# Kernel tuning notes

Hardware: AMD Instinct MI355X
Metric: run time of the kernel (lower is better)

Reference implementation:

```python
import jax, jax.numpy as jnp
from jax import lax
import numpy as np

D_MODEL = 1024
BATCH = 8
SEQ = 4096
DEPTH = 2
DEC_BATCH = 4
DEC_SEQ = 8192

HEAD_DIM = 64
N_ATTN_HEADS = 8
ATTN_WIDTH = N_ATTN_HEADS * HEAD_DIM
DILATED_PATTERNS = ((128, 1), (512, 4), (2048, 16))
ROT_DIM = HEAD_DIM // 4
ROPE_THETA = 500000.0
N_DN_HEADS = 4
DN_HEAD_DIM = 128
DN_WIDTH = N_DN_HEADS * DN_HEAD_DIM
CHUNK = 64
CONV_K = 5
D_FF = 2816
IN_WIDTH = 3 * ATTN_WIDTH + 4 * DN_WIDTH + 4 * N_DN_HEADS
MIX_WIDTH = ATTN_WIDTH + DN_WIDTH
N_MOD = 9
EPS = 1e-6


def _rmsnorm(x, w):
    xf = x.astype(jnp.float32)
    y = xf * lax.rsqrt(jnp.mean(xf * xf, axis=-1, keepdims=True) + EPS)
    return (y * w.astype(jnp.float32)).astype(x.dtype)


def _l2norm(x):
    return x * lax.rsqrt(jnp.sum(x * x, axis=-1, keepdims=True) + EPS)


def _partial_rope(x):
    S = x.shape[1]
    half = ROT_DIM // 2
    inv = ROPE_THETA ** (-jnp.arange(half, dtype=jnp.float32) / half)
    ang = jnp.arange(S, dtype=jnp.float32)[:, None] * inv[None, :]
    cos = jnp.cos(ang)[None, :, None, :]
    sin = jnp.sin(ang)[None, :, None, :]
    xr = x[..., :ROT_DIM].astype(jnp.float32)
    x1, x2 = xr[..., :half], xr[..., half:]
    rot = jnp.concatenate([x1 * cos - x2 * sin, x2 * cos + x1 * sin], axis=-1).astype(x.dtype)
    return jnp.concatenate([rot, x[..., ROT_DIM:]], axis=-1)


def _dilated_window_attn(q, k, v, dilation, radius):
    B, S, H, Dh = q.shape
    L = S // dilation
    G = B * dilation

    def to_sub(t):
        return t.reshape(B, L, dilation, H, Dh).transpose(0, 2, 1, 3, 4).reshape(G, L, H, Dh)

    qs, ks, vs = to_sub(q), to_sub(k), to_sub(v)
    nb = -(-L // radius)
    Lp = nb * radius
    qb = jnp.pad(qs, ((0, 0), (0, Lp - L), (0, 0), (0, 0))).reshape(G, nb, radius, H, Dh)

    def kblocks(t):
        tp = jnp.pad(t, ((0, 0), (radius, Lp - L + radius), (0, 0), (0, 0))).reshape(G, nb + 2, radius, H, Dh)
        return jnp.concatenate([tp[:, :-2], tp[:, 1:-1], tp[:, 2:]], axis=2)

    kb, vb = kblocks(ks), kblocks(vs)
    qpos = np.arange(nb)[:, None] * radius + np.arange(radius)[None, :]
    kpos = np.arange(nb)[:, None] * radius - radius + np.arange(3 * radius)[None, :]
    valid = ((kpos[:, None, :] >= 0) & (kpos[:, None, :] < L)
             & (np.abs(qpos[:, :, None] - kpos[:, None, :]) <= radius))

    scores = jnp.einsum('gnqhd,gnkhd->gnhqk', qb, kb).astype(jnp.float32) * (Dh ** -0.5)
    scores = jnp.where(valid[None, :, None], scores, -1e30)
    m = jnp.max(scores, axis=-1, keepdims=True)
    p = jnp.exp(scores - m)
    denom = jnp.sum(p, axis=-1, keepdims=True)
    o = jnp.einsum('gnhqk,gnkhd->gnhqd', p, vb.astype(jnp.float32)) / denom
    lse = (m + jnp.log(denom))[..., 0]

    o = o.transpose(0, 1, 3, 2, 4).reshape(G, Lp, H, Dh)[:, :L]
    o = o.reshape(B, dilation, L, H, Dh).transpose(0, 2, 1, 3, 4).reshape(B, S, H, Dh)
    lse = lse.transpose(0, 1, 3, 2).reshape(G, Lp, H)[:, :L]
    lse = lse.reshape(B, dilation, L, H).transpose(0, 2, 1, 3).reshape(B, S, H)
    return o, lse


def _short_conv(x, w):
    S = x.shape[1]
    pad = CONV_K // 2
    xp = jnp.pad(x, ((0, 0), (pad, pad), (0, 0)))
    y = xp[:, 0:S] * w[0]
    for j in range(1, CONV_K):
        y = y + xp[:, j:j + S] * w[j]
    return jax.nn.silu(y)


def _gated_delta_chunked(q, k, v, g, beta):
    B, S, H, Dk = q.shape
    Dv = v.shape[-1]
    N = S // CHUNK

    def chunks(t):
        return t.reshape(B, N, CHUNK, H, t.shape[-1]).transpose(1, 0, 3, 2, 4)

    qc, kc, vc = chunks(q), chunks(k), chunks(v)
    gc = jnp.cumsum(g.reshape(B, N, CHUNK, H).transpose(1, 0, 3, 2), axis=-1)
    bc = beta.reshape(B, N, CHUNK, H).transpose(1, 0, 3, 2)
    lower = np.tril(np.ones((CHUNK, CHUNK), dtype=bool))
    strict = np.tril(np.ones((CHUNK, CHUNK), dtype=bool), -1)
    decay = jnp.exp(jnp.where(lower, gc[..., :, None] - gc[..., None, :], -jnp.inf))
    kbeta = kc * bc[..., None]
    A = jnp.where(strict, jnp.einsum('nbhid,nbhjd->nbhij', kbeta, kc) * decay, 0.0)
    eye = jnp.eye(CHUNK, dtype=jnp.float32)
    T = lax.linalg.triangular_solve(eye + A, jnp.broadcast_to(eye, A.shape), left_side=True, lower=True)
    u = T @ (vc * bc[..., None])
    w = T @ (kbeta * jnp.exp(gc)[..., None])
    qk = jnp.einsum('nbhid,nbhjd->nbhij', qc, kc) * decay

    def step(state, xs):
        q_i, k_i, u_i, w_i, qk_i, g_i = xs
        v_new = u_i - w_i @ state
        o = (q_i * jnp.exp(g_i)[..., None]) @ state + qk_i @ v_new
        g_last = g_i[..., -1]
        k_dec = k_i * jnp.exp(g_last[..., None] - g_i)[..., None]
        state = state * jnp.exp(g_last)[..., None, None] + jnp.einsum('bhcd,bhce->bhde', k_dec, v_new)
        return state, o

    state0 = jnp.zeros((B, H, Dk, Dv), jnp.float32)
    _, o = lax.scan(step, state0, (qc, kc, u, w, qk, gc))
    return o.transpose(1, 0, 3, 2, 4).reshape(B, S, H, Dv)


def _mixer(h, w_in, conv_w, a_log, dt_bias, dn_norm, w_out):
    B, S, _ = h.shape
    proj = h @ w_in
    aq, ak, av, dn_qkv, z, a, b = jnp.split(
        proj, [ATTN_WIDTH, 2 * ATTN_WIDTH, 3 * ATTN_WIDTH, 3 * ATTN_WIDTH + 3 * DN_WIDTH,
               3 * ATTN_WIDTH + 4 * DN_WIDTH, 3 * ATTN_WIDTH + 4 * DN_WIDTH + 2 * N_DN_HEADS], axis=-1)

    aq = _partial_rope(aq.reshape(B, S, N_ATTN_HEADS, HEAD_DIM))
    ak = _partial_rope(ak.reshape(B, S, N_ATTN_HEADS, HEAD_DIM))
    av = av.reshape(B, S, N_ATTN_HEADS, HEAD_DIM)
    outs, lses = [], []
    for window, dil in DILATED_PATTERNS:
        o_g, lse_g = _dilated_window_attn(aq, ak, av, dil, window // (2 * dil))
        outs.append(o_g)
        lses.append(lse_g)
    wts = jax.nn.softmax(jnp.stack(lses, axis=0), axis=0)
    attn = jnp.sum(wts[..., None] * jnp.stack(outs, axis=0), axis=0)
    attn = attn.reshape(B, S, ATTN_WIDTH).astype(h.dtype)

    qkv = _short_conv(dn_qkv, conv_w).astype(jnp.float32)
    dq, dk, dv = jnp.split(qkv, 3, axis=-1)
    dq = _l2norm(dq.reshape(B, S, N_DN_HEADS, DN_HEAD_DIM)) * (DN_HEAD_DIM ** -0.5)
    dk = _l2norm(dk.reshape(B, S, N_DN_HEADS, DN_HEAD_DIM))
    dv = dv.reshape(B, S, N_DN_HEADS, DN_HEAD_DIM)
    a = a.astype(jnp.float32).reshape(B, S, 2, N_DN_HEADS)
    g = -jnp.exp(a_log.astype(jnp.float32)) * jax.nn.softplus(a + dt_bias.astype(jnp.float32))
    beta = jax.nn.sigmoid(b.astype(jnp.float32).reshape(B, S, 2, N_DN_HEADS))
    o_f = _gated_delta_chunked(dq, dk, dv, g[:, :, 0], beta[:, :, 0])
    flip = lambda t: jnp.flip(t, axis=1)
    o_b = flip(_gated_delta_chunked(flip(dq), flip(dk), flip(dv), flip(g[:, :, 1]), flip(beta[:, :, 1])))
    o = o_f + o_b
    zf = z.astype(jnp.float32).reshape(B, S, N_DN_HEADS, DN_HEAD_DIM)
    o = o * lax.rsqrt(jnp.mean(o * o, axis=-1, keepdims=True) + EPS) * dn_norm.astype(jnp.float32) * jax.nn.silu(zf)
    dn = o.reshape(B, S, DN_WIDTH).astype(h.dtype)

    return jnp.concatenate([attn, dn], axis=-1) @ w_out


def _swiglu(h, w_gate, w_up, w_down):
    return (jax.nn.silu(h @ w_gate) * (h @ w_up)) @ w_down


def _trunk(x, c, ada_w, ada_b, norm_ffn1, ffn1_w_gate, ffn1_w_up, ffn1_w_down, norm_mix, w_in, conv_w,
           a_log, dt_bias, dn_norm, w_out, norm_ffn2, ffn2_w_gate, ffn2_w_up, ffn2_w_down, norm_final):
    sc = jax.nn.silu(c)
    for l in range(DEPTH):
        mod = (sc @ ada_w[l] + ada_b[l])[:, None, :]
        sh1, sc1, gt1, sh2, sc2, gt2, sh3, sc3, gt3 = jnp.split(mod, N_MOD, axis=-1)
        h = _rmsnorm(x, norm_ffn1[l]) * (1 + sc1) + sh1
        x = x + 0.5 * gt1 * _swiglu(h, ffn1_w_gate[l], ffn1_w_up[l], ffn1_w_down[l])
        h = _rmsnorm(x, norm_mix[l]) * (1 + sc2) + sh2
        x = x + gt2 * _mixer(h, w_in[l], conv_w[l], a_log[l], dt_bias[l], dn_norm[l], w_out[l])
        h = _rmsnorm(x, norm_ffn2[l]) * (1 + sc3) + sh3
        x = x + 0.5 * gt3 * _swiglu(h, ffn2_w_gate[l], ffn2_w_up[l], ffn2_w_down[l])
    return _rmsnorm(x, norm_final)


def setup_inputs(seed: int = 0) -> dict:
    key = jax.random.key(seed)
    ks = jax.random.split(key, 24)
    f32 = jnp.float32
    D, F = D_MODEL, D_FF
    nrm = lambda k, shape, scale: jax.random.normal(k, shape, f32) * scale
    gain = lambda k, shape: 1.0 + 0.02 * jax.random.normal(k, shape, f32)
    dt = jnp.exp(jax.random.uniform(ks[13], (DEPTH, 2, N_DN_HEADS), f32, np.log(1e-3), np.log(1e-1)))
    return {
        "x_prompt": nrm(ks[0], (BATCH, SEQ, D), 1.0),
        "x_sample": nrm(ks[1], (DEC_BATCH, DEC_SEQ, D), 1.0),
        "c_prompt": nrm(ks[2], (BATCH, D), 1.0),
        "c_sample": nrm(ks[3], (DEC_BATCH, D), 1.0),
        "ada_w": nrm(ks[4], (DEPTH, D, N_MOD * D), D ** -0.5),
        "ada_b": nrm(ks[5], (DEPTH, N_MOD * D), 0.02),
        "norm_ffn1": gain(ks[6], (DEPTH, D)),
        "ffn1_w_gate": nrm(ks[7], (DEPTH, D, F), D ** -0.5),
        "ffn1_w_up": nrm(ks[8], (DEPTH, D, F), D ** -0.5),
        "ffn1_w_down": nrm(ks[9], (DEPTH, F, D), F ** -0.5),
        "norm_mix": gain(ks[10], (DEPTH, D)),
        "w_in": nrm(ks[11], (DEPTH, D, IN_WIDTH), D ** -0.5),
        "conv_w": nrm(ks[12], (DEPTH, CONV_K, 3 * DN_WIDTH), CONV_K ** -0.5),
        "a_log": jnp.log(jax.random.uniform(ks[14], (DEPTH, 2, N_DN_HEADS), f32, 1.0, 16.0)),
        "dt_bias": dt + jnp.log(-jnp.expm1(-dt)),
        "dn_norm": gain(ks[15], (DEPTH, DN_HEAD_DIM)),
        "w_out": nrm(ks[16], (DEPTH, MIX_WIDTH, D), MIX_WIDTH ** -0.5),
        "norm_ffn2": gain(ks[17], (DEPTH, D)),
        "ffn2_w_gate": nrm(ks[18], (DEPTH, D, F), D ** -0.5),
        "ffn2_w_up": nrm(ks[19], (DEPTH, D, F), D ** -0.5),
        "ffn2_w_down": nrm(ks[20], (DEPTH, F, D), F ** -0.5),
        "norm_final": gain(ks[21], (D,)),
    }


def reference(x_prompt, x_sample, c_prompt, c_sample, ada_w, ada_b, norm_ffn1, ffn1_w_gate, ffn1_w_up,
              ffn1_w_down, norm_mix, w_in, conv_w, a_log, dt_bias, dn_norm, w_out, norm_ffn2, ffn2_w_gate,
              ffn2_w_up, ffn2_w_down, norm_final):
    y_prompt = _trunk(x_prompt, c_prompt, ada_w, ada_b, norm_ffn1, ffn1_w_gate, ffn1_w_up, ffn1_w_down,
                      norm_mix, w_in, conv_w, a_log, dt_bias, dn_norm, w_out, norm_ffn2, ffn2_w_gate,
                      ffn2_w_up, ffn2_w_down, norm_final)
    y_sample = _trunk(x_sample, c_sample, ada_w, ada_b, norm_ffn1, ffn1_w_gate, ffn1_w_up, ffn1_w_down,
                      norm_mix, w_in, conv_w, a_log, dt_bias, dn_norm, w_out, norm_ffn2, ffn2_w_gate,
                      ffn2_w_up, ffn2_w_down, norm_final)
    return (y_prompt, y_sample)
```

## Files before the change

kernel.hip:

```cpp
#include <hip/hip_runtime.h>
#include <hip/hip_cooperative_groups.h>
#include <cstdio>
#include <cstdint>
namespace cg = cooperative_groups;
namespace pg8 {
#define PG8_LAS __attribute__((address_space(3)))
typedef unsigned short bf16_t;
typedef short bf16x8 __attribute__((ext_vector_type(8)));
typedef float f32x4 __attribute__((ext_vector_type(4)));
typedef unsigned u32x4 __attribute__((ext_vector_type(4)));
constexpr int BM = 256, BK = 64, HALF = 128, HTB = HALF * BK * 2  , STAGE_BYTES = 8 * HTB, NXCD = 8, WGM = 8;

__host__ __device__ __forceinline__ int lds_byte(int r, int c) { const int st = (r >> 4) * 2 + (c >> 5), rr = r & 15, cc = c & 31, ob = rr * 64 + cc * 2; return st * 1024 + (ob ^ (((ob >> 9) & 1) << 5)); }
__host__ __device__ __forceinline__ void stage_rc(int b, int& R, int& C) { const int st = b / 1024, sb = b % 1024, swz = sb ^ (((sb >> 9) & 1) << 5); R = (st >> 1) * 16 + swz / 64; C = (st & 1) * 32 + (swz % 64) / 2; }
__host__ __device__ __forceinline__ int perm32(int rho) { const int n = rho >> 4, i = rho & 15; return 8 * (i >> 2) + 4 * n + (i & 3); }

struct Unit { int pm, pn; };
struct Gemm { const bf16_t* A; const bf16_t* Bt; int M, N, K; };

struct StaticOrder {
    int nM, nN, nwg, G, c;
    __host__ __device__ void init(int M, int N, int G_, int c_) { nM = M / BM; nN = N / BM; nwg = nM * nN; G = G_; c = c_; }
    __host__ __device__ bool next(int i, Unit& u) const {
        const long L = (long)i * G + c; if (L >= nwg) return false;
// ... 163 lines not shown
            const bool last = (t == nt - 2);
            const char* a1 = cA + (size_t)(t + 1) * kstep;
            const char* a2 = last ? nA : cA + (size_t)(t + 2) * kstep; const char* b2 = last ? nB : cB + (size_t)(t + 2) * kstep;
            const char* a3 = a2 + kstep; const char* b3 = b2 + kstep;
            if (last && has_next) S.a_ready(nxt);
            if constexpr (SP2) {
            PG8_LDB(B0, 0, 0); PG8_LDB(B1, 0, 1); PG8_SCHED; PG8_LDA(At, 0, 0); PG8_STAGE(PG8_SA(1, 1), a1 + hstep, voffA);
            PG8_WAIT_V(8); PG8_WAIT_L(0); PG8_BAR; PG8_MMA(0, 0, At, B0); PG8_MMA(0, 1, At, B1); PG8_BAR; PG8_SCHED;
            PG8_LDA(At, 0, 1); PG8_STAGE(PG8_SB(0, 0), b2, voffB); PG8_STAGE(PG8_SB(0, 1), b2 + hstep, voffB); PG8_STAGE(PG8_SA(0, 0), a2, voffA);
            PG8_WAIT_V(8); PG8_WAIT_L(0); PG8_BAR; PG8_MMA(1, 0, At, B0); PG8_MMA(1, 1, At, B1); PG8_BAR; PG8_SCHED;
            PG8_LDB(B0, 1, 0); PG8_LDB(B1, 1, 1); PG8_SCHED; PG8_LDA(At, 1, 0); PG8_STAGE(PG8_SA(0, 1), a2 + hstep, voffA);
            PG8_WAIT_V(8); PG8_WAIT_L(0); PG8_BAR; PG8_MMA(0, 0, At, B0); PG8_MMA(0, 1, At, B1); PG8_BAR; PG8_SCHED;
            PG8_LDA(At, 1, 1); PG8_STAGE(PG8_SB(1, 0), b3, voffB); PG8_STAGE(PG8_SB(1, 1), b3 + hstep, voffB); PG8_STAGE(PG8_SA(1, 0), a3, voffA);
            PG8_WAIT_V(8); PG8_WAIT_L(0); PG8_BAR; PG8_MMA(1, 0, At, B0); PG8_MMA(1, 1, At, B1); PG8_BAR; PG8_SCHED;
            } else {
            PG8_LDB(B0, 0, 0); PG8_SCHED; PG8_LDA(At, 0, 0); PG8_STAGE(PG8_SA(1, 1), a1 + hstep, voffA);
            PG8_WAIT_L(8); PG8_BAR; PG8_WAIT_L(0); PG8_MMA(0, 0, At, B0); PG8_BAR; PG8_SCHED;
            PG8_LDB(B1, 0, 1); PG8_STAGE(PG8_SB(0, 0), b2, voffB);
            PG8_BAR; PG8_WAIT_L(0); PG8_MMA(0, 1, At, B1); PG8_BAR;
            PG8_LDA(At, 0, 1); PG8_STAGE(PG8_SA(0, 0), a2, voffA);
            PG8_BAR; PG8_WAIT_L(0); PG8_MMA(1, 0, At, B0); PG8_BAR; PG8_SCHED;
            PG8_STAGE(PG8_SB(0, 1), b2 + hstep, voffB);
            PG8_WAIT_V(6); PG8_BAR; PG8_MMA(1, 1, At, B1); PG8_BAR;
            PG8_LDB(B0, 1, 0); PG8_SCHED; PG8_LDA(At, 1, 0); PG8_STAGE(PG8_SA(0, 1), a2 + hstep, voffA);
            PG8_WAIT_L(8); PG8_BAR; PG8_WAIT_L(0); PG8_MMA(0, 0, At, B0); PG8_BAR; PG8_SCHED;
            PG8_LDB(B1, 1, 1); PG8_STAGE(PG8_SB(1, 0), b3, voffB);
            PG8_BAR; PG8_WAIT_L(0); PG8_MMA(0, 1, At, B1); PG8_BAR;
            PG8_LDA(At, 1, 1); PG8_STAGE(PG8_SA(1, 0), a3, voffA);
            PG8_BAR; PG8_WAIT_L(0); PG8_MMA(1, 0, At, B0); PG8_BAR; PG8_SCHED;
            PG8_STAGE(PG8_SB(1, 1), b3 + hstep, voffB);
            PG8_WAIT_V(6); PG8_BAR; PG8_MMA(1, 1, At, B1); PG8_BAR;
            }
        }
        if constexpr (ALIGN_EPI) { if (wr == 0) PG8_BAR; }
        if constexpr (!Epi::AFTER_DRAIN) { E(acc, cur, wr, wc, fr, fq); S.done(cur); }
        if (!has_next) break;
#pragma unroll
        for (int a = 0; a < 2; ++a)
#pragma unroll
            for (int b = 0; b < 2; ++b)
#pragma unroll
                for (int m = 0; m < 4; ++m)
#pragma unroll
                    for (int n = 0; n < 2; ++n) acc[a][b][m][n] = (f32x4){0.f, 0.f, 0.f, 0.f};
        cur = nxt; cA = nA; cB = nB; ++ui;
        if constexpr (ALIGN_EPI) { if (wr == 1) PG8_BAR; }
    }
    PG8_WAIT_V(0);
    if constexpr (!ALIGN_EPI) { if (wr == 0) PG8_BAR; }
    PG8_BAR;
    if constexpr (Epi::AFTER_DRAIN) { E.fused(acc, cur, wr, wc, fr, fq, lds, wid, lane); S.done(cur); }
#undef PG8_SA
#undef PG8_SB
#undef PG8_STAGE
#undef PG8_LDA
#undef PG8_LDB
#undef PG8_MMA
#undef PG8_WAIT_V
#undef PG8_WAIT_L
#undef PG8_BAR
#undef PG8_SCHED
}
}

#define LAS __attribute__((address_space(3)))
typedef unsigned short bf16;
typedef short bf16x8 __attribute__((ext_vector_type(8)));
typedef short s16x4 __attribute__((ext_vector_type(4)));
typedef float f32x4 __attribute__((ext_vector_type(4)));
typedef unsigned v4u __attribute__((ext_vector_type(4)));
typedef unsigned v2u __attribute__((ext_vector_type(2)));
#define MFMA16(a, b, c) __builtin_amdgcn_mfma_f32_16x16x32_bf16((a), (b), (c), 0, 0, 0)
#define CAT8(lo, hi) __builtin_shufflevector((lo), (hi), 0, 1, 2, 3, 4, 5, 6, 7)
#define LDS_WAIT() asm volatile("s_waitcnt lgkmcnt(0)" ::: "memory")

constexpr int D = 1024, FF = 2816, MH = 32768, NPROJ = 3840, INW = 3600;
constexpr float EPS = 1e-6f;
constexpr size_t MiB = 1u << 20;
constexpr size_t WS_MOD = 1 * MiB, WS_ROPE = 2 * MiB;
constexpr size_t WS_WGU1 = 4 * MiB, WS_WD1 = 15 * MiB, WS_WIN = 15 * MiB + 5632 * 1024, WS_WOUT = 28 * MiB, WS_WGU2 = 30 * MiB, WS_WD2 = 41 * MiB;
constexpr size_t WS_H = 48 * MiB, WS_DQ = 48 * MiB, WS_DK = 80 * MiB, WS_DV = 112 * MiB, WS_OF = 80 * MiB, WS_OB = 112 * MiB;
constexpr size_t WS_ACT = 112 * MiB, WS_PA = 144 * MiB, WS_Z = 240 * MiB, WS_CH = 272 * MiB, WS_PD = 272 * MiB, WS_OG = 272 * MiB, WS_LSE = 368 * MiB, WS_MIX = 374 * MiB;
constexpr size_t WS_AB = 496 * MiB, WS_GB = 498 * MiB, WS_GC = 500 * MiB, WS_END = 501 * MiB;
constexpr int LDS_BYTES = 151552;
constexpr int CHJOB = 57344;

__device__ __forceinline__ float bf2f(unsigned short v) { return __uint_as_float(((unsigned)v) << 16); }
__device__ __forceinline__ float bflo(unsigned w) { return __uint_as_float(w << 16); }
__device__ __forceinline__ float bfhi(unsigned w) { return __uint_as_float(w & 0xffff0000u); }
__device__ __forceinline__ unsigned pk2(float lo, float hi) { return pg8::cvt_pk_bf16(lo, hi); }
__device__ __forceinline__ float opaque_one() { float o = 1.0f; asm volatile("" : "+v"(o)); return o; }
__device__ __forceinline__ float silu(float v) { return v * __builtin_amdgcn_rcpf(1.0f + __expf(-v)); }
__device__ __forceinline__ float wave_sum(float v) {
#pragma unroll
    for (int o = 1; o < 64; o <<= 1) v += __shfl_xor(v, o);
    return v;
}
__device__ __forceinline__ bf16x8 pack8(const f32x4 a, const f32x4 b) {
    v4u w; w.x = pk2(a[0], a[1]); w.y = pk2(a[2], a[3]); w.z = pk2(b[0], b[1]); w.w = pk2(b[2], b[3]);
    return __builtin_bit_cast(bf16x8, w);
}
__device__ __forceinline__ f32x4 ld_bf4(const bf16* p) { const v2u w = *(const v2u*)p; return (f32x4){bflo(w.x), bfhi(w.x), bflo(w.y), bfhi(w.y)}; }

__device__ __forceinline__ void ph_mod(const float* c_prompt, const float* c_sample, const float* ada_w, const float* ada_b, float* MOD, LAS unsigned char* lds) {
    const int tid = pg8::otid(), lane = tid & 63, wave = tid >> 6;
    LAS float* sc = (LAS float*)lds;
    LAS float* red = (LAS float*)(lds + 49152);
    for (int i = tid; i < 12 * 1024; i += 512) { const int b = i >> 10, k = i & 1023; const float v = b < 8 ? c_prompt[b * 1024 + k] : c_sample[(b - 8) * 1024 + k]; sc[i] = silu(v); }
    __syncthreads();
    const int cl = tid & 7, kg = tid >> 3;
    for (int item = blockIdx.x; item < 576; item += gridDim.x) {
        const int layer = item / 288, cg32 = item % 288, col = cg32 * 32 + cl * 4;
        float acc[12][4];
#pragma unroll
        for (int b = 0; b < 12; ++b)
#pragma unroll
            for (int j = 0; j < 4; ++j) acc[b][j] = 0.f;
        const float* wp = ada_w + (size_t)layer * 1024 * 9216 + col;
#pragma unroll 4
        for (int kk = 0; kk < 16; ++kk) { const int k = kg * 16 + kk; const f32x4 w = *(const f32x4*)(wp + (size_t)k * 9216);
#pragma unroll
            for (int b = 0; b < 12; ++b) { const float s = sc[b * 1024 + k];
#pragma unroll
                for (int j = 0; j < 4; ++j) acc[b][j] += s * w[j]; } }
#pragma unroll
        for (int b = 0; b < 12; ++b)
#pragma unroll
            for (int j = 0; j < 4; ++j) { float v = acc[b][j]; v += __shfl_xor(v, 8); v += __shfl_xor(v, 16); v += __shfl_xor(v, 32); if ((lane >> 3) == 0) red[(wave * 8 + cl) * 48 + b * 4 + j] = v; }
        __syncthreads();
        if (tid < 384) { const int b = tid >> 5, c = tid & 31; float s = 0.f;
#pragma unroll
            for (int w = 0; w < 8; ++w) s += red[(w * 8 + (c >> 2)) * 48 + b * 4 + (c & 3)];
            MOD[(size_t)(layer * 12 + b) * 9216 + cg32 * 32 + c] = s + ada_b[layer * 9216 + cg32 * 32 + c]; }
        __syncthreads();
    }
}
__device__ __forceinline__ void ph_rope(float* ROPE) {
    for (int idx = blockIdx.x * 512 + pg8::otid(); idx < 8192 * 8; idx += gridDim.x * 512) {
        const int s = idx >> 3, i = idx & 7;
        const float inv = exp2f(-(float)i * 0.125f * 18.931568569324174f);
        const float ang = (float)s * inv;
        double rev = (double)ang * 0.15915494309189535; rev -= __builtin_rint(rev);
        const float fr = (float)rev;
        ROPE[s * 16 + i] = __builtin_amdgcn_cosf(fr); ROPE[s * 16 + 8 + i] = __builtin_amdgcn_sinf(fr);
    }
}
__device__ __forceinline__ void tr_item(const float* W, int K, int N, bf16* WT, int k0, int n0, int dst_row0, LAS float* scr, int lane) {
#pragma unroll 8
    for (int i = 0; i < 32; ++i) { const int kk = 2 * i + (lane >> 5), n = n0 + (lane & 31); scr[kk * 33 + (lane & 31)] = (n < N) ? W[(size_t)(k0 + kk) * N + n] : 0.f; }
    LDS_WAIT();
    const int c = lane & 7;
#pragma unroll
    for (int j = 0; j < 4; ++j) { const int n = (lane >> 3) + 8 * j; const LAS float* s = scr + (8 * c) * 33 + n;
        v4u o; o.x = pk2(s[0 * 33], s[1 * 33]); o.y = pk2(s[2 * 33], s[3 * 33]); o.z = pk2(s[4 * 33], s[5 * 33]); o.w = pk2(s[6 * 33], s[7 * 33]);
        *(v4u*)(WT + (size_t)(dst_row0 + n) * K + k0 + 8 * c) = o; }
    LDS_WAIT();
}
__device__ __forceinline__ void ph_wconv(const float* wg1, const float* wu1, const float* wd1, const float* wg2, const float* wu2, const float* wd2, const float* win, const float* wout,
                                         int layer, unsigned char* ws, LAS unsigned char* lds) {
    const int tid_ = pg8::otid(), lane = tid_ & 63, wave = tid_ >> 6;
    LAS float* scr = (LAS float*)(lds + wave * 16384);
    const int gw = blockIdx.x * 8 + wave, NGW = gridDim.x * 8;
    constexpr int I_GU = 16 * 88, I_DN = 44 * 32, I_IN = 16 * 120, I_OUT = 16 * 32;
    constexpr int NIT = 6 * I_GU + I_IN + I_OUT;
    static_assert(I_DN == I_GU, "item counts");
    for (int it = gw; it < NIT; it += NGW) {
        int r = it;
// ... 181 lines not shown
#pragma unroll
        for (int it = 0; it < 4; ++it) { const int i = 16 * it + l15; const float gi = gcs[i], bi = bts[i];
#pragma unroll
            for (int jt = 0; jt <= it; ++jt) { f32x4 c = {0.f, 0.f, 0.f, 0.f};
#pragma unroll
                for (int ks = 0; ks < 4; ++ks) c = MFMA16(kf[jt][ks], kf[it][ks], c);
                const f32x4 gj = *(const LAS f32x4*)(gcs + 16 * jt + 4 * g); f32x4 o;
#pragma unroll
                for (int rg = 0; rg < 4; ++rg) { const int j = 16 * jt + 4 * g + rg; o[rg] = (j < i) ? bi * c[rg] * __expf(gi - gj[rg]) : 0.f; }
                *(LAS f32x4*)(Al + i * 68 + 16 * jt + 4 * g) = o; } }
        unsigned char* chb = CH + (size_t)job * CHJOB;
        bf16* UT = (bf16*)chb; bf16* Wm = (bf16*)(chb + 16384); bf16* KT = (bf16*)(chb + 32768); bf16* QK = (bf16*)(chb + 49152);
#pragma unroll
        for (int it = 0; it < 4; ++it) { const int i = 16 * it + l15; const float gi = gcs[i];
            bf16x8 qfr[4];
#pragma unroll
            for (int ks = 0; ks < 4; ++ks) qfr[ks] = *(const bf16x8*)(DQ + (size_t)TOK(i) * 512 + h * 128 + 32 * ks + 8 * g);
#pragma unroll
            for (int jt = 0; jt < 4; ++jt) { v2u out = {0u, 0u};
                if (jt <= it) { f32x4 c = {0.f, 0.f, 0.f, 0.f};
#pragma unroll
                    for (int ks = 0; ks < 4; ++ks) c = MFMA16(kf[jt][ks], qfr[ks], c);
                    const f32x4 gj = *(const LAS f32x4*)(gcs + 16 * jt + 4 * g); f32x4 o;
#pragma unroll
                    for (int rg = 0; rg < 4; ++rg) { const int j = 16 * jt + 4 * g + rg; o[rg] = (j <= i) ? c[rg] * __expf(gi - gj[rg]) : 0.f; }
                    out.x = pk2(o[0], o[1]); out.y = pk2(o[2], o[3]); }
                *(v2u*)(QK + i * 64 + 16 * jt + 4 * g) = out; } }
        LDS_WAIT();
        float t[64];
#pragma unroll
        for (int i = 0; i < 64; ++i) { float a0 = 0.f, a1 = 0.f, a2 = 0.f, a3 = 0.f;
#pragma unroll
            for (int j4 = 0; j4 * 4 < i; ++j4) { const f32x4 a = *(const LAS f32x4*)(Al + i * 68 + 4 * j4);
                if (4 * j4 + 0 < i) a0 += a[0] * t[4 * j4 + 0];
                if (4 * j4 + 1 < i) a1 += a[1] * t[4 * j4 + 1];
                if (4 * j4 + 2 < i) a2 += a[2] * t[4 * j4 + 2];
                if (4 * j4 + 3 < i) a3 += a[3] * t[4 * j4 + 3]; }
            t[i] = ((lane == i) ? 1.f : 0.f) - ((a0 + a1) + (a2 + a3)); }
        const float bc = bts[lane], ec = bc * __expf(gcs[lane]);
        LDS_WAIT();
#pragma unroll
        for (int i = 0; i < 64; ++i) { const unsigned w = pk2(t[i] * bc, t[i] * ec); TP[i * 64 + lane] = (bf16)(w & 0xffffu); TPP[i * 64 + lane] = (bf16)(w >> 16); }
        LDS_WAIT();
        bf16x8 tf[4][2];
#pragma unroll
        for (int mt = 0; mt < 4; ++mt)
#pragma unroll
            for (int ks = 0; ks < 2; ++ks) tf[mt][ks] = *(const LAS bf16x8*)(TP + (16 * mt + l15) * 64 + 32 * ks + 8 * g);
        for (int nt = 0; nt < 8; ++nt) {
            bf16x8 vf[2];
#pragma unroll
            for (int ks = 0; ks < 2; ++ks)
#pragma unroll
                for (int e = 0; e < 8; ++e) vf[ks][e] = (short)DV[(size_t)TOK(32 * ks + 8 * g + e) * 512 + h * 128 + 16 * nt + l15];
#pragma unroll
            for (int mt = 0; mt < 4; ++mt) { f32x4 c = {0.f, 0.f, 0.f, 0.f};
#pragma unroll
                for (int ks = 0; ks < 2; ++ks) c = MFMA16(tf[mt][ks], vf[ks], c);
                c *= one;
                v2u w; w.x = pk2(c[0], c[1]); w.y = pk2(c[2], c[3]); *(v2u*)(UT + (16 * nt + l15) * 64 + 16 * mt + 4 * g) = w; }
        }
#pragma unroll
        for (int mt = 0; mt < 4; ++mt)
#pragma unroll
            for (int ks = 0; ks < 2; ++ks) tf[mt][ks] = *(const LAS bf16x8*)(TPP + (16 * mt + l15) * 64 + 32 * ks + 8 * g);
        for (int dt = 0; dt < 8; ++dt) {
            bf16x8 kt[2];
#pragma unroll
            for (int ks = 0; ks < 2; ++ks) {
#pragma unroll
                for (int e = 0; e < 8; ++e) kt[ks][e] = (short)DK[(size_t)TOK(32 * ks + 8 * g + e) * 512 + h * 128 + 16 * dt + l15];
                *(bf16x8*)(KT + (16 * dt + l15) * 64 + 32 * ks + 8 * g) = kt[ks]; }
#pragma unroll
            for (int mt = 0; mt < 4; ++mt) { f32x4 c = {0.f, 0.f, 0.f, 0.f};
#pragma unroll
                for (int ks = 0; ks < 2; ++ks) c = MFMA16(kt[ks], tf[mt][ks], c);
                c *= one;
                v2u w; w.x = pk2(c[0], c[1]); w.y = pk2(c[2], c[3]); *(v2u*)(Wm + (16 * mt + l15) * 128 + 16 * dt + 4 * g) = w; }
        }
        LDS_WAIT();
    }
}
#define TOKN(c, nn) (seqbase + (dir ? (S - 1 - (64 * (nn) + (c))) : (64 * (nn) + (c))))
constexpr int SC_W = 0, SC_Q = 17408, SC_QK = 34816, SC_KT = 44032, SC_BUF = 62464;
__device__ __forceinline__ void ph_scan(const bf16* DQ, const unsigned char* CH, const float* GC, bf16* OF, bf16* OB, int S, int lgS, int half, LAS unsigned char* lds) {
    const int tid = pg8::otid(), lane = tid & 63, wave = tid >> 6, l15 = lane & 15, g = lane >> 4;
    const float one = opaque_one();
    const int nchain = half ? 32 : 64, cps = S >> 6;
    for (int chain = blockIdx.x; chain < nchain; chain += gridDim.x) {
        const int dir = chain & 1, h = (chain >> 1) & 3, seq = chain >> 3, seqbase = seq << lgS, dv0 = wave * 16;
        bf16* OX = dir ? OB : OF;
        const int p0 = tid, p1 = tid + 512;
        const int wrow0 = p0 >> 4, wrow1 = p1 >> 4, wc = tid & 15;
        const int krow0 = tid >> 3, kc = tid & 7;
        f32x4 St[8];
#pragma unroll
        for (int t = 0; t < 8; ++t) St[t] = (f32x4){0.f, 0.f, 0.f, 0.f};
        v4u r[7]; v2u utn[4]; f32x4 gcn[4]; float gln;
#define SC_LOAD(n_) do { const int nn_ = (n_); const int job = ((seq * cps + nn_) << 3) | (h << 1) | dir; const unsigned char* chb = CH + (size_t)job * CHJOB; \
            const bf16* Wm_ = (const bf16*)(chb + 16384); const bf16* KT_ = (const bf16*)(chb + 32768); const bf16* QK_ = (const bf16*)(chb + 49152); const bf16* UT_ = (const bf16*)chb; \
            r[0] = *(const v4u*)(Wm_ + wrow0 * 128 + wc * 8); r[1] = *(const v4u*)(Wm_ + wrow1 * 128 + wc * 8); \
            r[2] = *(const v4u*)(DQ + (size_t)TOKN(wrow0, nn_) * 512 + h * 128 + wc * 8); r[3] = *(const v4u*)(DQ + (size_t)TOKN(wrow1, nn_) * 512 + h * 128 + wc * 8); \
            r[4] = *(const v4u*)(QK_ + krow0 * 64 + kc * 8); \
            r[5] = *(const v4u*)(KT_ + krow0 * 64 + kc * 8); r[6] = *(const v4u*)(KT_ + (krow0 + 64) * 64 + kc * 8); \
            _Pragma("unroll") for (int mt = 0; mt < 4; ++mt) { utn[mt] = *(const v2u*)(UT_ + (dv0 + l15) * 64 + 16 * mt + 4 * g); gcn[mt] = *(const f32x4*)(GC + (size_t)job * 64 + 16 * mt + 4 * g); } \
            gln = GC[(size_t)job * 64 + 63]; } while (0)
#define SC_STORE(buf) do { LAS unsigned char* b_ = (buf); \
            *(LAS v4u*)(b_ + SC_W + wrow0 * 272 + wc * 16) = r[0]; *(LAS v4u*)(b_ + SC_W + wrow1 * 272 + wc * 16) = r[1]; \
            *(LAS v4u*)(b_ + SC_Q + wrow0 * 272 + wc * 16) = r[2]; *(LAS v4u*)(b_ + SC_Q + wrow1 * 272 + wc * 16) = r[3]; \
            *(LAS v4u*)(b_ + SC_QK + krow0 * 144 + kc * 16) = r[4]; \
            *(LAS v4u*)(b_ + SC_KT + krow0 * 144 + kc * 16) = r[5]; *(LAS v4u*)(b_ + SC_KT + (krow0 + 64) * 144 + kc * 16) = r[6]; } while (0)
        __syncthreads();
        SC_LOAD(0);
        SC_STORE(lds);
        __syncthreads();
        for (int n = 0; n < cps; ++n) {
            LAS unsigned char* buf = lds + (n & 1) * SC_BUF;
            v2u ut[4]; f32x4 gcv[4];
#pragma unroll
            for (int mt = 0; mt < 4; ++mt) { ut[mt] = utn[mt]; gcv[mt] = gcn[mt]; }
            const float glast = gln;
            const int ncur = n;
            if (n + 1 < cps) SC_LOAD(n + 1);
            bf16x8 sb[4];
#pragma unroll
            for (int ks = 0; ks < 4; ++ks) sb[ks] = pack8(St[2 * ks] * one, St[2 * ks + 1] * one);
            f32x4 vnew[4], o[4];
#pragma unroll
            for (int mt = 0; mt < 4; ++mt) { const int i = 16 * mt + l15;
                const LAS unsigned char* wrow = buf + SC_W + i * 272 + 8 * g; const LAS unsigned char* qrow = buf + SC_Q + i * 272 + 8 * g;
                f32x4 ws = {0.f, 0.f, 0.f, 0.f}, o1 = ws;
#pragma unroll
                for (int ks = 0; ks < 4; ++ks) {
                    const s16x4 wlo = *(const LAS s16x4*)(wrow + 64 * ks), whi = *(const LAS s16x4*)(wrow + 64 * ks + 32);
                    ws = MFMA16(CAT8(wlo, whi), sb[ks], ws);
                    const s16x4 qlo = *(const LAS s16x4*)(qrow + 64 * ks), qhi = *(const LAS s16x4*)(qrow + 64 * ks + 32);
                    o1 = MFMA16(CAT8(qlo, qhi), sb[ks], o1); }
                const f32x4 u4 = {bflo(ut[mt].x), bfhi(ut[mt].x), bflo(ut[mt].y), bfhi(ut[mt].y)};
                vnew[mt] = u4 - ws;
#pragma unroll
                for (int rg = 0; rg < 4; ++rg) o1[rg] *= __expf(gcv[mt][rg]);
                o[mt] = o1; }
            bf16x8 vb[2];
#pragma unroll
            for (int k2 = 0; k2 < 2; ++k2) vb[k2] = pack8(vnew[2 * k2], vnew[2 * k2 + 1]);
#pragma unroll
            for (int mt = 0; mt < 4; ++mt) { const LAS unsigned char* qkrow = buf + SC_QK + (16 * mt + l15) * 144 + 8 * g;
#pragma unroll
                for (int k2 = 0; k2 < 2; ++k2) { const s16x4 lo = *(const LAS s16x4*)(qkrow + 64 * k2), hi = *(const LAS s16x4*)(qkrow + 64 * k2 + 32); o[mt] = MFMA16(CAT8(lo, hi), vb[k2], o[mt]); } }
            {
#pragma unroll
            for (int mt = 0; mt < 4; ++mt)
#pragma unroll
                for (int rg = 0; rg < 4; ++rg) { const int tk = TOKN(16 * mt + 4 * g + rg, ncur); OX[(size_t)tk * 512 + h * 128 + dv0 + l15] = (bf16)(pk2(o[mt][rg] * one, 0.f) & 0xffffu); } }
            const float eg = __expf(glast);
#pragma unroll
            for (int mt = 0; mt < 4; ++mt)
#pragma unroll
                for (int rg = 0; rg < 4; ++rg) vnew[mt][rg] *= __expf(glast - gcv[mt][rg]);
#pragma unroll
            for (int k2 = 0; k2 < 2; ++k2) vb[k2] = pack8(vnew[2 * k2], vnew[2 * k2 + 1]);
#pragma unroll
            for (int t = 0; t < 8; ++t) { St[t] *= eg; const LAS unsigned char* ktrow = buf + SC_KT + (16 * t + l15) * 144 + 8 * g;
#pragma unroll
                for (int k2 = 0; k2 < 2; ++k2) { const s16x4 lo = *(const LAS s16x4*)(ktrow + 64 * k2), hi = *(const LAS s16x4*)(ktrow + 64 * k2 + 32); St[t] = MFMA16(CAT8(lo, hi), vb[k2], St[t]); } }
            if (n + 1 < cps) SC_STORE(lds + ((n + 1) & 1) * SC_BUF);
            __syncthreads();
        }
#undef SC_LOAD
#undef SC_STORE
    }
#undef TOKN
#undef TOK
}
__device__ __forceinline__ void ph_post(const bf16* OG, const float* LSE, const bf16* OF, const bf16* OB, const bf16* Z, const float* dn_norm, bf16* MIX) {
    const int tid_ = pg8::otid(), lane = tid_ & 63, wave = tid_ >> 6;
    const int gw = blockIdx.x * 8 + wave, NGW = gridDim.x * 8;
    f32x4 nw0 = *(const f32x4*)(dn_norm + (lane & 15) * 8), nw1 = *(const f32x4*)(dn_norm + (lane & 15) * 8 + 4);
    for (int t = gw; t < MH; t += NGW) {
        {   const int hd = lane >> 3;
            const float l0 = LSE[((size_t)0 * MH + t) * 8 + hd], l1 = LSE[((size_t)1 * MH + t) * 8 + hd], l2 = LSE[((size_t)2 * MH + t) * 8 + hd];
            const float mx = fmaxf(l0, fmaxf(l1, l2));
            float w0 = __expf(l0 - mx), w1 = __expf(l1 - mx), w2 = __expf(l2 - mx); const float inv = 1.0f / (w0 + w1 + w2); w0 *= inv; w1 *= inv; w2 *= inv;
            const v4u a = *(const v4u*)(OG + ((size_t)0 * MH + t) * 512 + lane * 8), b = *(const v4u*)(OG + ((size_t)1 * MH + t) * 512 + lane * 8), c = *(const v4u*)(OG + ((size_t)2 * MH + t) * 512 + lane * 8);
            v4u o;
#pragma unroll
            for (int e = 0; e < 4; ++e) o[e] = pk2(w0 * bflo(a[e]) + w1 * bflo(b[e]) + w2 * bflo(c[e]), w0 * bfhi(a[e]) + w1 * bfhi(b[e]) + w2 * bfhi(c[e]));
            *(v4u*)(MIX + (size_t)t * 1024 + lane * 8) = o; }
        {   const v4u a = *(const v4u*)(OF + (size_t)t * 512 + lane * 8), b = *(const v4u*)(OB + (size_t)t * 512 + lane * 8), z = *(const v4u*)(Z + (size_t)t * 512 + lane * 8);
            float ov[8]; float ss = 0.f;
#pragma unroll
            for (int e = 0; e < 4; ++e) { ov[2 * e] = bflo(a[e]) + bflo(b[e]); ov[2 * e + 1] = bfhi(a[e]) + bfhi(b[e]); ss += ov[2 * e] * ov[2 * e] + ov[2 * e + 1] * ov[2 * e + 1]; }
            ss += __shfl_xor(ss, 1); ss += __shfl_xor(ss, 2); ss += __shfl_xor(ss, 4); ss += __shfl_xor(ss, 8);
            const float rs = __builtin_amdgcn_rsqf(ss * (1.0f / 128.0f) + EPS);
            v4u o;
#pragma unroll
            for (int e = 0; e < 4; ++e) { const float n0 = (e < 2) ? nw0[2 * e] : nw1[2 * e - 4], n1 = (e < 2) ? nw0[2 * e + 1] : nw1[2 * e - 3];
                o[e] = pk2(ov[2 * e] * rs * n0 * silu(bflo(z[e])), ov[2 * e + 1] * rs * n1 * silu(bfhi(z[e]))); }
            *(v4u*)(MIX + (size_t)t * 1024 + 512 + lane * 8) = o; }
    }
}
#define XB_TMO      128
#define XB_XCNT(j)  (256  + 64 * (j))
#define XB_XSUB(j)  (1280 + 64 * (j))
#define XB_XGEN(j)  (2304 + 64 * (j))
#define XB_TOP      3328
#define XB_TOPGEN   3392
#define XCD_BAR_WORDS 3456
#define XB_SPIN_CAP (1u << 18)

__device__ __forceinline__ unsigned xb_ld(unsigned* p)              { return __hip_atomic_load(p, __ATOMIC_RELAXED, __HIP_MEMORY_SCOPE_AGENT); }
__device__ __forceinline__ unsigned xb_add(unsigned* p, unsigned v) { return __hip_atomic_fetch_add(p, v, __ATOMIC_RELAXED, __HIP_MEMORY_SCOPE_AGENT); }
__device__ __forceinline__ unsigned xb_xcc_id() { return (unsigned)__builtin_amdgcn_s_getreg((3 << 11) | 20) & 0xFu; }
#define XB_SPIN(cond, bar) do { unsigned _sp = 0; while (cond) { __builtin_amdgcn_s_sleep(1); \
    if ((++_sp & 255u) == 0u) { if (xb_ld(&(bar)[XB_TMO])) break; if (_sp > XB_SPIN_CAP) { atomicAdd(&(bar)[XB_TMO], 1u); break; } } } } while (0)

struct XcdBarrier {
    unsigned* bar; unsigned x;
    volatile LAS unsigned* st;
};

__device__ __forceinline__ XcdBarrier xcd_barrier_post(unsigned* bar, volatile LAS unsigned* st) {
    XcdBarrier b; b.bar = bar; b.x = xb_xcc_id(); b.st = st;
    if (threadIdx.x == 0) (void)xb_add(&bar[XB_XCNT(b.x)], 1u);
    return b;
}
__device__ __forceinline__ void xcd_barrier_complete(unsigned* bar, unsigned x, unsigned& nloc, unsigned& nx) {
    const unsigned G = gridDim.x * gridDim.y * gridDim.z;
    unsigned sum, cnt, mine, sp = 0u;
    for (;;) {
        sum = 0u; cnt = 0u; mine = 0u;
#pragma unroll
        for (unsigned j = 0; j < 16; ++j) { const unsigned c = xb_ld(&bar[XB_XCNT(j)]); sum += c; cnt += (c > 0u) ? 1u : 0u; mine = (j == x) ? c : mine; }
        if (sum == G) break;
        __builtin_amdgcn_s_sleep(1);
        if ((++sp & 255u) == 0u) { if (xb_ld(&bar[XB_TMO])) break; if (sp > XB_SPIN_CAP) { atomicAdd(&bar[XB_TMO], 1u); break; } }
    }
    nloc = mine > 0u ? mine : 1u; nx = cnt > 0u ? cnt : 1u;
}

__device__ __forceinline__ void xcd_barrier(const XcdBarrier& b) {
    asm volatile("s_waitcnt vmcnt(0)" ::: "memory");
    __syncthreads();
    if (threadIdx.x == 0) {
        unsigned* bar = b.bar;
        __builtin_amdgcn_s_waitcnt(0);
        unsigned nloc = b.st[0], nx = b.st[1];
        if (nloc == 0u) { xcd_barrier_complete(bar, b.x, nloc, nx); b.st[0] = nloc; b.st[1] = nx; }
        const unsigned old = xb_add(&bar[XB_XSUB(b.x)], 1u);
        const unsigned gen = old / nloc;
        if (old + 1u == (gen + 1u) * nloc) {
            __builtin_amdgcn_fence(__ATOMIC_RELEASE, "agent");
            asm volatile("s_waitcnt vmcnt(0)" ::: "memory");
            const unsigned og = xb_add(&bar[XB_TOP], 1u);
// ... 123 lines not shown
```

Baseline: 9.798 ms.

## Warp-specialize DeltaNet scan into loader and compute waves with staged output

```diff
diff --git a/kernel.hip b/kernel.hip
--- a/kernel.hip
+++ b/kernel.hip
@@ -269,7 +269,7 @@
 constexpr size_t WS_H = 48 * MiB, WS_DQ = 48 * MiB, WS_DK = 80 * MiB, WS_DV = 112 * MiB, WS_OF = 80 * MiB, WS_OB = 112 * MiB;
 constexpr size_t WS_ACT = 112 * MiB, WS_PA = 144 * MiB, WS_Z = 240 * MiB, WS_CH = 272 * MiB, WS_PD = 272 * MiB, WS_OG = 272 * MiB, WS_LSE = 368 * MiB, WS_MIX = 374 * MiB;
 constexpr size_t WS_AB = 496 * MiB, WS_GB = 498 * MiB, WS_GC = 500 * MiB, WS_END = 501 * MiB;
-constexpr int LDS_BYTES = 151552;
+constexpr int LDS_BYTES = 163840;
 constexpr int CHJOB = 57344;
 
 __device__ __forceinline__ float bf2f(unsigned short v) { return __uint_as_float(((unsigned)v) << 16); }
@@ -617,94 +617,135 @@
     }
 }
 #define TOKN(c, nn) (seqbase + (dir ? (S - 1 - (64 * (nn) + (c))) : (64 * (nn) + (c))))
-constexpr int SC_W = 0, SC_Q = 17408, SC_QK = 34816, SC_KT = 44032, SC_BUF = 62464;
+constexpr int SC_PW = 288, SC_PK = 160;
+constexpr int SC_W = 0, SC_Q = 64 * SC_PW, SC_QK = 2 * 64 * SC_PW, SC_KT = SC_QK + 64 * SC_PK, SC_GC = SC_KT + 128 * SC_PK, SC_BUF = SC_GC + 256;
+static_assert(2 * SC_BUF + 4 * 5120 <= LDS_BYTES - 256, "scan LDS image");
 __device__ __forceinline__ void ph_scan(const bf16* DQ, const unsigned char* CH, const float* GC, bf16* OF, bf16* OB, int S, int lgS, int half, LAS unsigned char* lds) {
-    const int tid = pg8::otid(), lane = tid & 63, wave = tid >> 6, l15 = lane & 15, g = lane >> 4;
+    const int wave = __builtin_amdgcn_readfirstlane(pg8::otid() >> 6);
     const float one = opaque_one();
+#define SC_BAR() do { asm volatile("s_waitcnt lgkmcnt(0)" ::: "memory"); __builtin_amdgcn_s_barrier(); asm volatile("" ::: "memory"); } while (0)
     const int nchain = half ? 32 : 64, cps = S >> 6;
     for (int chain = blockIdx.x; chain < nchain; chain += gridDim.x) {
-        const int dir = chain & 1, h = (chain >> 1) & 3, seq = chain >> 3, seqbase = seq << lgS, dv0 = wave * 16;
-        bf16* OX = dir ? OB : OF;
-        const int p0 = tid, p1 = tid + 512;
-        const int wrow0 = p0 >> 4, wrow1 = p1 >> 4, wc = tid & 15;
-        const int krow0 = tid >> 3, kc = tid & 7;
-        f32x4 St[8];
-#pragma unroll
-        for (int t = 0; t < 8; ++t) St[t] = (f32x4){0.f, 0.f, 0.f, 0.f};
-        v4u r[7]; v2u utn[4]; f32x4 gcn[4]; float gln;
-#define SC_LOAD(n_) do { const int nn_ = (n_); const int job = ((seq * cps + nn_) << 3) | (h << 1) | dir; const unsigned char* chb = CH + (size_t)job * CHJOB; \
-            const bf16* Wm_ = (const bf16*)(chb + 16384); const bf16* KT_ = (const bf16*)(chb + 32768); const bf16* QK_ = (const bf16*)(chb + 49152); const bf16* UT_ = (const bf16*)chb; \
-            r[0] = *(const v4u*)(Wm_ + wrow0 * 128 + wc * 8); r[1] = *(const v4u*)(Wm_ + wrow1 * 128 + wc * 8); \
-            r[2] = *(const v4u*)(DQ + (size_t)TOKN(wrow0, nn_) * 512 + h * 128 + wc * 8); r[3] = *(const v4u*)(DQ + (size_t)TOKN(wrow1, nn_) * 512 + h * 128 + wc * 8); \
-            r[4] = *(const v4u*)(QK_ + krow0 * 64 + kc * 8); \
-            r[5] = *(const v4u*)(KT_ + krow0 * 64 + kc * 8); r[6] = *(const v4u*)(KT_ + (krow0 + 64) * 64 + kc * 8); \
-            _Pragma("unroll") for (int mt = 0; mt < 4; ++mt) { utn[mt] = *(const v2u*)(UT_ + (dv0 + l15) * 64 + 16 * mt + 4 * g); gcn[mt] = *(const f32x4*)(GC + (size_t)job * 64 + 16 * mt + 4 * g); } \
-            gln = GC[(size_t)job * 64 + 63]; } while (0)
-#define SC_STORE(buf) do { LAS unsigned char* b_ = (buf); \
-            *(LAS v4u*)(b_ + SC_W + wrow0 * 272 + wc * 16) = r[0]; *(LAS v4u*)(b_ + SC_W + wrow1 * 272 + wc * 16) = r[1]; \
-            *(LAS v4u*)(b_ + SC_Q + wrow0 * 272 + wc * 16) = r[2]; *(LAS v4u*)(b_ + SC_Q + wrow1 * 272 + wc * 16) = r[3]; \
-            *(LAS v4u*)(b_ + SC_QK + krow0 * 144 + kc * 16) = r[4]; \
-            *(LAS v4u*)(b_ + SC_KT + krow0 * 144 + kc * 16) = r[5]; *(LAS v4u*)(b_ + SC_KT + (krow0 + 64) * 144 + kc * 16) = r[6]; } while (0)
+        const int dir = chain & 1, h = (chain >> 1) & 3, seq = chain >> 3, seqbase = seq << lgS;
         __syncthreads();
-        SC_LOAD(0);
-        SC_STORE(lds);
-        __syncthreads();
-        for (int n = 0; n < cps; ++n) {
-            LAS unsigned char* buf = lds + (n & 1) * SC_BUF;
-            v2u ut[4]; f32x4 gcv[4];
-#pragma unroll
-            for (int mt = 0; mt < 4; ++mt) { ut[mt] = utn[mt]; gcv[mt] = gcn[mt]; }
-            const float glast = gln;
-            const int ncur = n;
-            if (n + 1 < cps) SC_LOAD(n + 1);
-            bf16x8 sb[4];
-#pragma unroll
-            for (int ks = 0; ks < 4; ++ks) sb[ks] = pack8(St[2 * ks] * one, St[2 * ks + 1] * one);
-            f32x4 vnew[4], o[4];
-#pragma unroll
-            for (int mt = 0; mt < 4; ++mt) { const int i = 16 * mt + l15;
-                const LAS unsigned char* wrow = buf + SC_W + i * 272 + 8 * g; const LAS unsigned char* qrow = buf + SC_Q + i * 272 + 8 * g;
-                f32x4 ws = {0.f, 0.f, 0.f, 0.f}, o1 = ws;
-#pragma unroll
-                for (int ks = 0; ks < 4; ++ks) {
-                    const s16x4 wlo = *(const LAS s16x4*)(wrow + 64 * ks), whi = *(const LAS s16x4*)(wrow + 64 * ks + 32);
-                    ws = MFMA16(CAT8(wlo, whi), sb[ks], ws);
-                    const s16x4 qlo = *(const LAS s16x4*)(qrow + 64 * ks), qhi = *(const LAS s16x4*)(qrow + 64 * ks + 32);
-                    o1 = MFMA16(CAT8(qlo, qhi), sb[ks], o1); }
-                const f32x4 u4 = {bflo(ut[mt].x), bfhi(ut[mt].x), bflo(ut[mt].y), bfhi(ut[mt].y)};
-                vnew[mt] = u4 - ws;
-#pragma unroll
-                for (int rg = 0; rg < 4; ++rg) o1[rg] *= __expf(gcv[mt][rg]);
-                o[mt] = o1; }
-            bf16x8 vb[2];
-#pragma unroll
-            for (int k2 = 0; k2 < 2; ++k2) vb[k2] = pack8(vnew[2 * k2], vnew[2 * k2 + 1]);
-#pragma unroll
-            for (int mt = 0; mt < 4; ++mt) { const LAS unsigned char* qkrow = buf + SC_QK + (16 * mt + l15) * 144 + 8 * g;
-#pragma unroll
-                for (int k2 = 0; k2 < 2; ++k2) { const s16x4 lo = *(const LAS s16x4*)(qkrow + 64 * k2), hi = *(const LAS s16x4*)(qkrow + 64 * k2 + 32); o[mt] = MFMA16(CAT8(lo, hi), vb[k2], o[mt]); } }
-            {
-#pragma unroll
-            for (int mt = 0; mt < 4; ++mt)
-#pragma unroll
-                for (int rg = 0; rg < 4; ++rg) { const int tk = TOKN(16 * mt + 4 * g + rg, ncur); OX[(size_t)tk * 512 + h * 128 + dv0 + l15] = (bf16)(pk2(o[mt][rg] * one, 0.f) & 0xffffu); } }
-            const float eg = __expf(glast);
-#pragma unroll
-            for (int mt = 0; mt < 4; ++mt)
-#pragma unroll
-                for (int rg = 0; rg < 4; ++rg) vnew[mt][rg] *= __expf(glast - gcv[mt][rg]);
-#pragma unroll
-            for (int k2 = 0; k2 < 2; ++k2) vb[k2] = pack8(vnew[2 * k2], vnew[2 * k2 + 1]);
-#pragma unroll
-            for (int t = 0; t < 8; ++t) { St[t] *= eg; const LAS unsigned char* ktrow = buf + SC_KT + (16 * t + l15) * 144 + 8 * g;
-#pragma unroll
-                for (int k2 = 0; k2 < 2; ++k2) { const s16x4 lo = *(const LAS s16x4*)(ktrow + 64 * k2), hi = *(const LAS s16x4*)(ktrow + 64 * k2 + 32); St[t] = MFMA16(CAT8(lo, hi), vb[k2], St[t]); } }
-            if (n + 1 < cps) SC_STORE(lds + ((n + 1) & 1) * SC_BUF);
-            __syncthreads();
-        }
-#undef SC_LOAD
-#undef SC_STORE
-    }
+        if (wave >= 4) {
+            const int lt = pg8::otid() - 256;
+            const int wr0 = lt >> 4, wc = lt & 15, kr0 = lt >> 3, kc = lt & 7;
+            v4u rwA[4], rqA[4], rkA[2], rtA[4], rwB[4], rqB[4], rkB[2], rtB[4]; f32x4 rgA = {0.f, 0.f, 0.f, 0.f}, rgB = rgA;
+#define SC_LD(rw, rq, rk, rt, rg, n_) do { const int nn_ = (n_); const int job = ((seq * cps + nn_) << 3) | (h << 1) | dir; const unsigned char* chb = CH + (size_t)job * CHJOB; \
+                const bf16* Wm_ = (const bf16*)(chb + 16384); const bf16* KT_ = (const bf16*)(chb + 32768); const bf16* QK_ = (const bf16*)(chb + 49152); \
+                _Pragma("unroll") for (int k = 0; k < 4; ++k) { rw[k] = *(const v4u*)(Wm_ + (wr0 + 16 * k) * 128 + wc * 8); rq[k] = *(const v4u*)(DQ + (size_t)TOKN(wr0 + 16 * k, nn_) * 512 + h * 128 + wc * 8); rt[k] = *(const v4u*)(KT_ + (kr0 + 32 * k) * 64 + kc * 8); } \
+                _Pragma("unroll") for (int k = 0; k < 2; ++k) rk[k] = *(const v4u*)(QK_ + (kr0 + 32 * k) * 64 + kc * 8); \
+                if (lt < 16) rg = *(const f32x4*)(GC + (size_t)job * 64 + 4 * lt); } while (0)
+#define SC_ST(rw, rq, rk, rt, rg, n_) do { LAS unsigned char* b_ = lds + ((n_) & 1) * SC_BUF; \
+                _Pragma("unroll") for (int k = 0; k < 4; ++k) { *(LAS v4u*)(b_ + SC_W + (wr0 + 16 * k) * SC_PW + wc * 16) = rw[k]; *(LAS v4u*)(b_ + SC_Q + (wr0 + 16 * k) * SC_PW + wc * 16) = rq[k]; *(LAS v4u*)(b_ + SC_KT + (kr0 + 32 * k) * SC_PK + kc * 16) = rt[k]; } \
+                _Pragma("unroll") for (int k = 0; k < 2; ++k) *(LAS v4u*)(b_ + SC_QK + (kr0 + 32 * k) * SC_PK + kc * 16) = rk[k]; \
+                if (lt < 16) *(LAS f32x4*)(b_ + SC_GC + 16 * lt) = rg; } while (0)
+            SC_LD(rwA, rqA, rkA, rtA, rgA, 0);
+            for (int n = 0; n < cps; n += 2) {
+                SC_LD(rwB, rqB, rkB, rtB, rgB, n + 1);
+                SC_ST(rwA, rqA, rkA, rtA, rgA, n);
+                SC_BAR();
+                if (n + 2 < cps) SC_LD(rwA, rqA, rkA, rtA, rgA, n + 2);
+                SC_ST(rwB, rqB, rkB, rtB, rgB, n + 1);
+                SC_BAR();
+            }
+#undef SC_LD
+#undef SC_ST
+            SC_BAR();
+        } else {
+            const int tidc = pg8::otid(), lane = tidc & 63, l15 = lane & 15, g = lane >> 4;
+            const int dv0 = wave * 32;
+            LAS unsigned char* ost = lds + 2 * SC_BUF + wave * 5120;
+            bf16* OX = dir ? OB : OF;
+            f32x4 St[8][2];
+#pragma unroll
+            for (int t = 0; t < 8; ++t) { St[t][0] = (f32x4){0.f, 0.f, 0.f, 0.f}; St[t][1] = St[t][0]; }
+            v2u utA[4][2];
+#define SC_UT(UT__, n_) do { const int jb_ = ((seq * cps + (n_)) << 3) | (h << 1) | dir; const bf16* UT_ = (const bf16*)(CH + (size_t)jb_ * CHJOB); \
+                _Pragma("unroll") for (int mt = 0; mt < 4; ++mt) _Pragma("unroll") for (int nt = 0; nt < 2; ++nt) UT__[mt][nt] = *(const v2u*)(UT_ + (dv0 + 16 * nt + l15) * 64 + 16 * mt + 4 * g); } while (0)
+            SC_UT(utA, 0);
+            SC_BAR();
+#define SC_FRAG(p_) CAT8(*(const LAS s16x4*)(p_), *(const LAS s16x4*)((p_) + 32))
+            for (int n = 0; n < cps; ++n) {
+                const LAS unsigned char* buf = lds + (n & 1) * SC_BUF;
+                const LAS float* gcl = (const LAS float*)(buf + SC_GC);
+                const float glast = gcl[63];
+                bf16x8 sb[4][2];
+#pragma unroll
+                for (int ks = 0; ks < 4; ++ks)
+#pragma unroll
+                    for (int nt = 0; nt < 2; ++nt) sb[ks][nt] = pack8(St[2 * ks][nt] * one, St[2 * ks + 1][nt] * one);
+                f32x4 vnew[4][2];
+#pragma unroll
+                for (int mt = 0; mt < 4; ++mt) { const LAS unsigned char* wrow = buf + SC_W + (16 * mt + l15) * SC_PW + 8 * g;
+                    bf16x8 wf[4];
+#pragma unroll
+                    for (int ks = 0; ks < 4; ++ks) wf[ks] = SC_FRAG(wrow + 64 * ks);
+                    __builtin_amdgcn_sched_barrier(0);
+                    f32x4 ws0 = {0.f, 0.f, 0.f, 0.f}, ws1 = ws0;
+#pragma unroll
+                    for (int ks = 0; ks < 4; ++ks) { ws0 = MFMA16(wf[ks], sb[ks][0], ws0); ws1 = MFMA16(wf[ks], sb[ks][1], ws1); }
+                    vnew[mt][0] = (f32x4){bflo(utA[mt][0].x), bfhi(utA[mt][0].x), bflo(utA[mt][0].y), bfhi(utA[mt][0].y)} - ws0;
+                    vnew[mt][1] = (f32x4){bflo(utA[mt][1].x), bfhi(utA[mt][1].x), bflo(utA[mt][1].y), bfhi(utA[mt][1].y)} - ws1;
+                    __builtin_amdgcn_sched_barrier(0);
+                }
+                if (n + 1 < cps) SC_UT(utA, n + 1);
+                bf16x8 vb[2][2], vbs[2][2];
+#pragma unroll
+                for (int k2 = 0; k2 < 2; ++k2)
+#pragma unroll
+                    for (int nt = 0; nt < 2; ++nt) vb[k2][nt] = pack8(vnew[2 * k2][nt], vnew[2 * k2 + 1][nt]);
+#pragma unroll
+                for (int mt = 0; mt < 4; ++mt) { const LAS unsigned char* qrow = buf + SC_Q + (16 * mt + l15) * SC_PW + 8 * g; const LAS unsigned char* qkrow = buf + SC_QK + (16 * mt + l15) * SC_PK + 8 * g;
+                    bf16x8 qf[4], kf2[2];
+#pragma unroll
+                    for (int ks = 0; ks < 4; ++ks) qf[ks] = SC_FRAG(qrow + 64 * ks);
+#pragma unroll
+                    for (int k2 = 0; k2 < 2; ++k2) kf2[k2] = SC_FRAG(qkrow + 64 * k2);
+                    const f32x4 gv = *(const LAS f32x4*)(gcl + 16 * mt + 4 * g);
+                    __builtin_amdgcn_sched_barrier(0);
+                    f32x4 o0 = {0.f, 0.f, 0.f, 0.f}, o1 = o0;
+#pragma unroll
+                    for (int ks = 0; ks < 4; ++ks) { o0 = MFMA16(qf[ks], sb[ks][0], o0); o1 = MFMA16(qf[ks], sb[ks][1], o1); }
+#pragma unroll
+                    for (int rg = 0; rg < 4; ++rg) { const float e = __expf(gv[rg]); o0[rg] *= e; o1[rg] *= e; }
+#pragma unroll
+                    for (int k2 = 0; k2 < 2; ++k2) { o0 = MFMA16(kf2[k2], vb[k2][0], o0); o1 = MFMA16(kf2[k2], vb[k2][1], o1); }
+#pragma unroll
+                    for (int rg = 0; rg < 4; ++rg) { LAS bf16* osp = (LAS bf16*)(ost + (16 * mt + 4 * g + rg) * 80) + l15;
+                        osp[0] = (bf16)(pk2(o0[rg] * one, 0.f) & 0xffffu); osp[16] = (bf16)(pk2(o1[rg] * one, 0.f) & 0xffffu); }
+                    __builtin_amdgcn_sched_barrier(0); }
+                const float eg = __expf(glast);
+#pragma unroll
+                for (int mt = 0; mt < 4; ++mt) { const f32x4 gv = *(const LAS f32x4*)(gcl + 16 * mt + 4 * g);
+#pragma unroll
+                    for (int rg = 0; rg < 4; ++rg) { const float f = __expf(glast - gv[rg]); vnew[mt][0][rg] *= f; vnew[mt][1][rg] *= f; } }
+#pragma unroll
+                for (int k2 = 0; k2 < 2; ++k2)
+#pragma unroll
+                    for (int nt = 0; nt < 2; ++nt) vbs[k2][nt] = pack8(vnew[2 * k2][nt], vnew[2 * k2 + 1][nt]);
+#pragma unroll
+                for (int tp = 0; tp < 4; ++tp) { bf16x8 kt4[2][2];
+#pragma unroll
+                    for (int tt = 0; tt < 2; ++tt) { const LAS unsigned char* ktrow = buf + SC_KT + (16 * (2 * tp + tt) + l15) * SC_PK + 8 * g; kt4[tt][0] = SC_FRAG(ktrow); kt4[tt][1] = SC_FRAG(ktrow + 64); }
+                    __builtin_amdgcn_sched_barrier(0);
+#pragma unroll
+                    for (int tt = 0; tt < 2; ++tt) { const int t = 2 * tp + tt; St[t][0] *= eg; St[t][1] *= eg;
+#pragma unroll
+                        for (int k2 = 0; k2 < 2; ++k2) { St[t][0] = MFMA16(kt4[tt][k2], vbs[k2][0], St[t][0]); St[t][1] = MFMA16(kt4[tt][k2], vbs[k2][1], St[t][1]); } }
+                    __builtin_amdgcn_sched_barrier(0); }
+                asm volatile("s_waitcnt lgkmcnt(0)" ::: "memory");
+#pragma unroll
+                for (int j = 0; j < 4; ++j) { const int c_ = (lane >> 2) + 16 * j; const v4u ov = *(const LAS v4u*)(ost + c_ * 80 + (lane & 3) * 16);
+                    *(v4u*)(OX + (size_t)TOKN(c_, n) * 512 + h * 128 + dv0 + (lane & 3) * 8) = ov; }
+                SC_BAR();
+            }
+#undef SC_FRAG
+#undef SC_UT
+        }
+    }
+#undef SC_BAR
 #undef TOKN
 #undef TOK
 }
```

After: 9.644 ms. No clear change (-1.6%).
